# Optimization experiments

Hardware: AMD Instinct MI355X
Metric: run time of the kernel (lower is better)

## Reference

```python
"""Bidirectional hybrid encoder trunk: DEPTH layers, each with parallel head groups
(bidirectional chunked gated DeltaNet | bidirectional Hawk RG-LRU) sharing one combined
input projection and one output projection, followed by a ConvGLU channel mixer and a
Gemma-3n style gated per-layer input embedding, then a final RMSNorm.
Inputs: x (BATCH, SEQ, D_MODEL), p (DEPTH, BATCH, SEQ, PLE_DIM), weights stacked over DEPTH.
Output: (BATCH, SEQ, D_MODEL).
"""
import math
import jax, jax.numpy as jnp
from jax import lax


D_MODEL = 1024
BATCH = 32
SEQ = 2048
DEPTH = 4

D_MIX = D_MODEL
DN_HEADS = 4
DN_HEAD_DIM = 128
DN_WIDTH = DN_HEADS * DN_HEAD_DIM
LRU_WIDTH = D_MIX - DN_WIDTH
LRU_BLOCKS = 8
LRU_BLOCK = LRU_WIDTH // LRU_BLOCKS
LRU_C = 8.0
SHORT_CONV = 4
SHORT_CONV_LEFT = 2
FFN_CONV = 3
FFN_CONV_LEFT = 1
D_FF = 2816
PLE_DIM = 256
CHUNK = 64
EPS = 1e-6

Q_OFF = 0
K_OFF = DN_WIDTH
V_OFF = 2 * DN_WIDTH
Z_OFF = 3 * DN_WIDTH
BETA_OFF = 4 * DN_WIDTH
ALPHA_OFF = BETA_OFF + 2 * DN_HEADS
LX_OFF = ALPHA_OFF + 2 * DN_HEADS
LG_OFF = LX_OFF + LRU_WIDTH
IN_COLS = LG_OFF + LRU_WIDTH


def rmsnorm(x, g):
    x32 = x.astype(jnp.float32)
    y = x32 * lax.rsqrt(jnp.mean(x32 * x32, axis=-1, keepdims=True) + EPS)
    return (y * g.astype(jnp.float32)).astype(x.dtype)


def l2norm(x):
    x32 = x.astype(jnp.float32)
    return (x32 * lax.rsqrt(jnp.sum(x32 * x32, axis=-1, keepdims=True) + EPS)).astype(x.dtype)


def dwconv(x, w, left):
    k = w.shape[0]
    s = x.shape[1]
    xp = jnp.pad(x, ((0, 0), (left, k - 1 - left), (0, 0)))
    out = xp[:, 0:s] * w[0]
    for j in range(1, k):
        out = out + xp[:, j:j + s] * w[j]
    return out


def flip(t):
    return jnp.flip(t, axis=1)


def gated_delta_chunked(q, k, v, g, beta):
    B, S, H, Dk = q.shape
    Dv = v.shape[-1]
    N = S // CHUNK
    f32 = jnp.float32

    def chunks(t):
        t = t.astype(f32).reshape((B, N, CHUNK) + t.shape[2:])
        return jnp.moveaxis(t, 3, 1)

    qc = chunks(q) * (Dk ** -0.5)
    kc, vc, gc, bc = chunks(k), chunks(v), chunks(g), chunks(beta)
    gcum = jnp.cumsum(gc, axis=-1)
    idx = jnp.arange(CHUNK)
    incl = idx[:, None] >= idx[None, :]
    strict = idx[:, None] > idx[None, :]
    decay = jnp.exp(jnp.where(incl, gcum[..., :, None] - gcum[..., None, :], -jnp.inf))
    kb = kc * bc[..., None]
    a_mat = jnp.where(strict, jnp.einsum('bhnid,bhnjd->bhnij', kb, kc) * decay, 0.0)
    rhs = jnp.concatenate([vc * bc[..., None], kb * jnp.exp(gcum)[..., None]], axis=-1)
    sol = lax.linalg.triangular_solve(a_mat, rhs, left_side=True, lower=True, unit_diagonal=True)
    u, w = sol[..., :Dv], sol[..., Dv:]
    attn = jnp.einsum('bhnid,bhnjd->bhnij', qc, kc) * decay
    glast = gcum[..., -1:]
    q_dec = qc * jnp.exp(gcum)[..., None]
    k_dec = kc * jnp.exp(glast - gcum)[..., None]
    cdec = jnp.exp(glast[..., 0])
    xs = tuple(jnp.moveaxis(t, 2, 0) for t in (q_dec, k_dec, w, u, attn, cdec))

    def step(state, inp):
        qd, kd, wi, ui, ai, cd = inp
        v_new = ui - jnp.einsum('bhcd,bhde->bhce', wi, state)
        o = jnp.einsum('bhcd,bhde->bhce', qd, state) + jnp.einsum('bhij,bhje->bhie', ai, v_new)
        state = state * cd[..., None, None] + jnp.einsum('bhcd,bhce->bhde', kd, v_new)
        return state, o

    state0 = jnp.zeros((B, H, Dk, Dv), f32)
    _, o = lax.scan(step, state0, xs)
    o = jnp.transpose(o, (1, 0, 3, 2, 4)).reshape(B, S, H, Dv)
    return o.astype(v.dtype)


def rglru(x, wa, ba, wx, bx, lam):
    B, S, W = x.shape
    xr = x.reshape(B, S, LRU_BLOCKS, LRU_BLOCK)
    r = jax.nn.sigmoid(jnp.einsum('bsnc,ncd->bsnd', xr, wa).reshape(B, S, W) + ba)
    ig = jax.nn.sigmoid(jnp.einsum('bsnc,ncd->bsnd', xr, wx).reshape(B, S, W) + bx)
    log_a = -LRU_C * r.astype(jnp.float32) * jax.nn.softplus(-lam.astype(jnp.float32))
    a = jnp.exp(log_a)
    b = jnp.sqrt(-jnp.expm1(2.0 * log_a)) * (ig * x).astype(jnp.float32)

    def combine(e1, e2):
        a1, b1 = e1
        a2, b2 = e2
        return a1 * a2, a2 * b1 + b2

    _, h = lax.associative_scan(combine, (a, b), axis=1)
    return h.astype(x.dtype)


def setup_inputs(seed: int = 0) -> dict:
    key = jax.random.key(seed)
    ks = iter(jax.random.split(key, 32))
    f32 = jnp.float32

    def nrm(shape, scale):
        return scale * jax.random.normal(next(ks), shape, f32)

    def gain(shape):
        return 1.0 + nrm(shape, 0.02)

    L, H = DEPTH, DN_HEADS
    x = nrm((BATCH, SEQ, D_MODEL), 1.0)
    p = nrm((DEPTH, BATCH, SEQ, PLE_DIM), 1.0)
    norm1_g = gain((L, D_MODEL))
    w_in = nrm((L, D_MODEL, IN_COLS), D_MODEL ** -0.5)
    dn_conv_w = nrm((L, SHORT_CONV, 3 * DN_WIDTH), SHORT_CONV ** -0.5)
    dn_a_log = jnp.log(jax.random.uniform(next(ks), (L, 2, H), f32, 1.0, 16.0))
    dt = jnp.exp(jax.random.uniform(next(ks), (L, 2, H), f32, math.log(1e-3), math.log(1e-1)))
    dn_dt_bias = dt + jnp.log(-jnp.expm1(-dt))
    dn_norm_g = gain((L, DN_HEAD_DIM))
    lru_conv_w = nrm((L, SHORT_CONV, LRU_WIDTH), SHORT_CONV ** -0.5)
    lru_conv_b = nrm((L, LRU_WIDTH), 0.02)
    lru_wa = nrm((L, 2, LRU_BLOCKS, LRU_BLOCK, LRU_BLOCK), LRU_BLOCK ** -0.5)
    lru_ba = nrm((L, 2, LRU_WIDTH), 0.02)
    lru_wx = nrm((L, 2, LRU_BLOCKS, LRU_BLOCK, LRU_BLOCK), LRU_BLOCK ** -0.5)
    lru_bx = nrm((L, 2, LRU_WIDTH), 0.02)
    a0 = jax.random.uniform(next(ks), (L, 2, LRU_WIDTH), f32, 0.9, 0.999) ** (1.0 / LRU_C)
    lru_lambda = jnp.log(a0) - jnp.log1p(-a0)
    lru_norm_g = gain((L, LRU_WIDTH))
    w_out = nrm((L, D_MIX, D_MODEL), D_MIX ** -0.5)
    norm2_g = gain((L, D_MODEL))
    ffn_wg = nrm((L, D_MODEL, D_FF), D_MODEL ** -0.5)
    ffn_wu = nrm((L, D_MODEL, D_FF), D_MODEL ** -0.5)
    ffn_conv_w = nrm((L, FFN_CONV, D_FF), FFN_CONV ** -0.5)
    ffn_conv_b = nrm((L, D_FF), 0.02)
    ffn_wd = nrm((L, D_FF, D_MODEL), D_FF ** -0.5)
    ple_norm_g = gain((L, D_MODEL))
    ple_wg = nrm((L, D_MODEL, D_MODEL), D_MODEL ** -0.5)
    ple_bg = nrm((L, D_MODEL), 0.02)
    ple_wp = nrm((L, PLE_DIM, D_MODEL), PLE_DIM ** -0.5)
    final_g = gain((D_MODEL,))
    return {'x': x, 'p': p, 'norm1_g': norm1_g, 'w_in': w_in, 'dn_conv_w': dn_conv_w,
            'dn_a_log': dn_a_log, 'dn_dt_bias': dn_dt_bias, 'dn_norm_g': dn_norm_g,
            'lru_conv_w': lru_conv_w, 'lru_conv_b': lru_conv_b, 'lru_wa': lru_wa, 'lru_ba': lru_ba,
            'lru_wx': lru_wx, 'lru_bx': lru_bx, 'lru_lambda': lru_lambda, 'lru_norm_g': lru_norm_g,
            'w_out': w_out, 'norm2_g': norm2_g, 'ffn_wg': ffn_wg, 'ffn_wu': ffn_wu,
            'ffn_conv_w': ffn_conv_w, 'ffn_conv_b': ffn_conv_b, 'ffn_wd': ffn_wd,
            'ple_norm_g': ple_norm_g, 'ple_wg': ple_wg, 'ple_bg': ple_bg, 'ple_wp': ple_wp,
            'final_g': final_g}


def reference(x, p, norm1_g, w_in, dn_conv_w, dn_a_log, dn_dt_bias, dn_norm_g,
              lru_conv_w, lru_conv_b, lru_wa, lru_ba, lru_wx, lru_bx, lru_lambda, lru_norm_g,
              w_out, norm2_g, ffn_wg, ffn_wu, ffn_conv_w, ffn_conv_b, ffn_wd,
              ple_norm_g, ple_wg, ple_bg, ple_wp, final_g):
    B, S, _ = x.shape
    H, Dh = DN_HEADS, DN_HEAD_DIM
    r = x
    for i in range(DEPTH):
        h = rmsnorm(r, norm1_g[i])
        proj = h @ w_in[i]
        qkv = jax.nn.silu(dwconv(proj[..., Q_OFF:Z_OFF], dn_conv_w[i], SHORT_CONV_LEFT))
        q = l2norm(qkv[..., Q_OFF:K_OFF].reshape(B, S, H, Dh))
        k = l2norm(qkv[..., K_OFF:V_OFF].reshape(B, S, H, Dh))
        v = qkv[..., V_OFF:Z_OFF].reshape(B, S, H, Dh)
        z = proj[..., Z_OFF:BETA_OFF].reshape(B, S, H, Dh)
        beta = jax.nn.sigmoid(proj[..., BETA_OFF:ALPHA_OFF].reshape(B, S, 2, H))
        alpha = proj[..., ALPHA_OFF:LX_OFF].reshape(B, S, 2, H).astype(jnp.float32)
        g = -jnp.exp(dn_a_log[i].astype(jnp.float32)) * jax.nn.softplus(alpha + dn_dt_bias[i].astype(jnp.float32))
        o_f = gated_delta_chunked(q, k, v, g[:, :, 0], beta[:, :, 0])
        o_b = flip(gated_delta_chunked(flip(q), flip(k), flip(v), flip(g[:, :, 1]), flip(beta[:, :, 1])))
        dn_out = (rmsnorm(o_f + o_b, dn_norm_g[i]) * jax.nn.silu(z)).reshape(B, S, DN_WIDTH)
        xc = dwconv(proj[..., LX_OFF:LG_OFF], lru_conv_w[i], SHORT_CONV_LEFT) + lru_conv_b[i]
        h_f = rglru(xc, lru_wa[i, 0], lru_ba[i, 0], lru_wx[i, 0], lru_bx[i, 0], lru_lambda[i, 0])
        h_b = flip(rglru(flip(xc), lru_wa[i, 1], lru_ba[i, 1], lru_wx[i, 1], lru_bx[i, 1], lru_lambda[i, 1]))
        lru_out = rmsnorm(jax.nn.gelu(proj[..., LG_OFF:IN_COLS]) * (h_f + h_b), lru_norm_g[i])
        r = r + jnp.concatenate([dn_out, lru_out], axis=-1) @ w_out[i]
        h2 = rmsnorm(r, norm2_g[i])
        gate = dwconv(h2 @ ffn_wg[i], ffn_conv_w[i], FFN_CONV_LEFT) + ffn_conv_b[i]
        r = r + (jax.nn.gelu(gate) * (h2 @ ffn_wu[i])) @ ffn_wd[i]
        pg = jax.nn.sigmoid(rmsnorm(r, ple_norm_g[i]) @ ple_wg[i] + ple_bg[i])
        r = r + pg * (p[i] @ ple_wp[i])
    return rmsnorm(r, final_g)
```

## Files before the change

kernel.hip:

```cpp
#include <hip/hip_runtime.h>
#include <hip/hip_cooperative_groups.h>
#include <cstdio>
#include <cstdint>
namespace cg = cooperative_groups;

#define LAS __attribute__((address_space(3)))
typedef unsigned short bf16_t;
typedef short bf16x8 __attribute__((ext_vector_type(8)));
typedef short s16x4 __attribute__((ext_vector_type(4)));
typedef float f32x2 __attribute__((ext_vector_type(2)));
typedef float f32x4 __attribute__((ext_vector_type(4)));
typedef float f32x16 __attribute__((ext_vector_type(16)));
typedef unsigned u32x4 __attribute__((ext_vector_type(4)));
typedef unsigned u32x2 __attribute__((ext_vector_type(2)));
typedef __bf16 bfx2_t __attribute__((ext_vector_type(2)));

constexpr int M_TOK = 65536, DM = 1024, SEQ = 2048, NB = 32, NL = 4;
constexpr int FF = 2816, PLE = 256, INC = 3088;
constexpr float EPS = 1e-6f;

constexpr size_t MiB = 1u << 20;
constexpr size_t WS_SS = 0;
constexpr size_t WS_WIN = 4 * MiB;
constexpr size_t WS_WOUT = WS_WIN + 26 * MiB;
// ... 380 lines not shown
          tr_item(src, 64, 64, dst, 64, nullptr, RmId(), scr, sub, lane); }
    }
    const float* x = pin(pt, I_X); bf16_t* rb = (bf16_t*)(ws + WS_RB); u64* ss0 = (u64*)(ws + WS_SSP);
    for (int m = gw; m < M_TOK; m += NGW) { const f32x4* xr = (const f32x4*)(x + (size_t)m * DM) + lane; u32x2* o = (u32x2*)(rb + (size_t)m * DM) + lane; float s = 0.f;
#pragma unroll
        for (int j = 0; j < 4; ++j) { const f32x4 v = xr[64 * j]; s += (v[0] * v[0] + v[1] * v[1]) + (v[2] * v[2] + v[3] * v[3]); o[64 * j] = pk4(v); }
#pragma unroll
        for (int o2 = 1; o2 < 64; o2 <<= 1) s += __shfl_xor(s, o2);
        if (lane == 0) ss0[m] = ss_fix(s); }
}

__device__ __forceinline__ void lru_wave(PT pt, LAS unsigned char* wl, int wi, int layer, int lane) {
    asm volatile("" : "+v"(lane));
    unsigned char* ws = pws(pt);
    const int dq = wi & 3, n = (wi >> 2) & 7, dir = (wi >> 5) & 1, b = wi >> 6;
    const int fr = lane & 15, fq = lane >> 4;
    LAS unsigned char* XC = wl; LAS float* CW = (LAS float*)(wl + 2048);
#pragma unroll
    for (int tap = 0; tap < 4; ++tap) CW[tap * 64 + lane] = pin(pt, I_LCW)[((size_t)layer * 4 + tap) * 512 + 64 * n + lane];
    CW[256 + lane] = pin(pt, I_LCB)[(size_t)layer * 512 + 64 * n + lane];
    const bf16_t* wbase = (const bf16_t*)(ws + WS_WAT) + ((((size_t)layer * 2 + dir) * 8 + n) * 2) * 4096;
    bf16x8 Ba[2], Bx[2];
#pragma unroll
    for (int ks = 0; ks < 2; ++ks) { Ba[ks] = *(const bf16x8*)(wbase + (16 * dq + fr) * 64 + 32 * ks + 8 * fq); Bx[ks] = *(const bf16x8*)(wbase + 4096 + (16 * dq + fr) * 64 + 32 * ks + 8 * fq); }
    const int dch = 64 * n + 16 * dq + fr; const size_t pidx = ((size_t)layer * 2 + dir) * 512 + dch;
    const float ba = pin(pt, I_LBA)[pidx], bx = pin(pt, I_LBX)[pidx], sp8 = 8.0f * softplus_f(-pin(pt, I_LAM)[pidx]);
    const bf16_t* plx = (const bf16_t*)(ws + WS_PLX) + (size_t)b * SEQ * 512 + 64 * n;
    bf16_t* hout = (bf16_t*)(ws + (dir ? WS_HB : WS_HF)) + (size_t)b * SEQ * 512 + dch;
    const int ti = lane >> 2, cq = lane & 3;
    LDS_FENCE();
    float hprev = 0.f;
    for (int sc = 0; sc < 128; ++sc) {
        { const int tt = dir ? (SEQ - 1 - (16 * sc + ti)) : (16 * sc + ti);
          f32x4 xa[4];
#pragma unroll
          for (int q = 0; q < 4; ++q) xa[q] = *(const LAS f32x4*)(CW + 256 + 16 * cq + 4 * q);
#pragma unroll
          for (int tap = 0; tap < 4; ++tap) { const int t2 = tt + tap - 2;
              if (t2 >= 0 && t2 < SEQ) { const u32x4 x0 = *(const u32x4*)(plx + (size_t)t2 * 512 + 16 * cq), x1 = *(const u32x4*)(plx + (size_t)t2 * 512 + 16 * cq + 8);
                  const f32x4 w0 = *(const LAS f32x4*)(CW + tap * 64 + 16 * cq), w1 = *(const LAS f32x4*)(CW + tap * 64 + 16 * cq + 4), w2 = *(const LAS f32x4*)(CW + tap * 64 + 16 * cq + 8), w3 = *(const LAS f32x4*)(CW + tap * 64 + 16 * cq + 12);
                  xa[0][0] += w0[0] * bflo(x0.x); xa[0][1] += w0[1] * bfhi(x0.x); xa[0][2] += w0[2] * bflo(x0.y); xa[0][3] += w0[3] * bfhi(x0.y);
                  xa[1][0] += w1[0] * bflo(x0.z); xa[1][1] += w1[1] * bfhi(x0.z); xa[1][2] += w1[2] * bflo(x0.w); xa[1][3] += w1[3] * bfhi(x0.w);
                  xa[2][0] += w2[0] * bflo(x1.x); xa[2][1] += w2[1] * bfhi(x1.x); xa[2][2] += w2[2] * bflo(x1.y); xa[2][3] += w2[3] * bfhi(x1.y);
                  xa[3][0] += w3[0] * bflo(x1.z); xa[3][1] += w3[1] * bfhi(x1.z); xa[3][2] += w3[2] * bflo(x1.w); xa[3][3] += w3[3] * bfhi(x1.w); } }
          u32x4 o0, o1; o0.x = pk2(xa[0][0], xa[0][1]); o0.y = pk2(xa[0][2], xa[0][3]); o0.z = pk2(xa[1][0], xa[1][1]); o0.w = pk2(xa[1][2], xa[1][3]);
          o1.x = pk2(xa[2][0], xa[2][1]); o1.y = pk2(xa[2][2], xa[2][3]); o1.z = pk2(xa[3][0], xa[3][1]); o1.w = pk2(xa[3][2], xa[3][3]);
          *(LAS u32x4*)(XC + swz64(ti, 16 * cq)) = o0; *(LAS u32x4*)(XC + swz64(ti, 16 * cq + 8)) = o1; }
        LDS_FENCE();
        const bf16x8 A0 = *(const LAS bf16x8*)(XC + swz64(fr, 8 * fq)), A1 = *(const LAS bf16x8*)(XC + swz64(fr, 32 + 8 * fq));
        f32x4 ca = {0.f, 0.f, 0.f, 0.f}, cx = {0.f, 0.f, 0.f, 0.f};
        ca = MFMA16(A0, Ba[0], ca); ca = MFMA16(A1, Ba[1], ca); cx = MFMA16(A0, Bx[0], cx); cx = MFMA16(A1, Bx[1], cx);
        float Ac[4], Hc[4];
#pragma unroll
        for (int jj = 0; jj < 4; ++jj) { const float xv = bf2f(*(const LAS unsigned short*)(XC + swz64(4 * fq + jj, 16 * dq + fr)));
            const float r = sigm(ca[jj] + ba), ig = sigm(cx[jj] + bx), a = fexp(-r * sp8);
            const float bt = sqrtf(fmaxf(1.0f - a * a, 0.f)) * ig * xv;
            Hc[jj] = jj ? (a * Hc[jj - 1] + bt) : bt; Ac[jj] = jj ? (a * Ac[jj - 1]) : a; }
        LDS_FENCE();
        float A = Ac[3], Bv = Hc[3];
        { const float A1s = __shfl_up(A, 16), B1s = __shfl_up(Bv, 16); if (fq >= 1) { Bv = A * B1s + Bv; A = A * A1s; } }
        { const float A2s = __shfl_up(A, 32), B2s = __shfl_up(Bv, 32); if (fq >= 2) { Bv = A * B2s + Bv; A = A * A2s; } }
        float Ae = __shfl_up(A, 16), Be = __shfl_up(Bv, 16); if (fq == 0) { Ae = 1.f; Be = 0.f; }
        const float hin = Ae * hprev + Be;
        float hv[4];
#pragma unroll
        for (int jj = 0; jj < 4; ++jj) hv[jj] = Ac[jj] * hin + Hc[jj];
        hprev = __shfl(hv[3], 48 + fr);
#pragma unroll
        for (int jj = 0; jj < 4; ++jj) { const int i = 4 * fq + jj; const int t2 = dir ? (SEQ - 1 - (16 * sc + i)) : (16 * sc + i);
            hout[(size_t)t2 * 512] = (bf16_t)(pk2(hv[jj], 0.f) & 0xffffu); }
    }
}

constexpr int DP_BUF0 = 0, DP_BUF1 = 49152, DP_KL = 49152, DP_QL = 49152 + 16384, DP_VL = 49152 + 32768, DP_VEC = 98304;
__device__ __forceinline__ void dp_item(PT pt, LAS unsigned char* lds, int item, int layer, int tid, int lane, int w) {
    asm volatile("" : "+v"(tid)); lane = tid & 63; asm volatile("" : "+s"(w));
    unsigned char* ws = pws(pt);
    const int b = item >> 7, h = (item >> 5) & 3, n = item & 31;
    const size_t rowbase = (size_t)b * SEQ + 64 * n;
    LAS float* VEC = (LAS float*)(lds + DP_VEC);
    __syncthreads();
    { const int i = tid >> 3, c = tid & 7; const int t = 64 * n + i; const size_t R = rowbase + i;
      const bf16_t* pq = (const bf16_t*)(ws + WS_PQKV);
#pragma unroll 1
      for (int mat = 0; mat < 3; ++mat) { const int colb = mat * 512 + h * 128 + 16 * c;
          f32x4 a[4] = {{0.f, 0.f, 0.f, 0.f}, {0.f, 0.f, 0.f, 0.f}, {0.f, 0.f, 0.f, 0.f}, {0.f, 0.f, 0.f, 0.f}};
#pragma unroll
          for (int tap = 0; tap < 4; ++tap) { const int t2 = t + tap - 2;
              if (t2 >= 0 && t2 < SEQ) { const bf16_t* xp = pq + (R + tap - 2) * 1536 + colb; const u32x4 x0 = *(const u32x4*)xp, x1 = *(const u32x4*)(xp + 8);
                  const float* wp = pin(pt, I_DNCW) + ((size_t)layer * 4 + tap) * 1536 + colb; const f32x4 w0 = *(const f32x4*)wp, w1 = *(const f32x4*)(wp + 4), w2 = *(const f32x4*)(wp + 8), w3 = *(const f32x4*)(wp + 12);
                  a[0][0] += w0[0] * bflo(x0.x); a[0][1] += w0[1] * bfhi(x0.x); a[0][2] += w0[2] * bflo(x0.y); a[0][3] += w0[3] * bfhi(x0.y);
                  a[1][0] += w1[0] * bflo(x0.z); a[1][1] += w1[1] * bfhi(x0.z); a[1][2] += w1[2] * bflo(x0.w); a[1][3] += w1[3] * bfhi(x0.w);
                  a[2][0] += w2[0] * bflo(x1.x); a[2][1] += w2[1] * bfhi(x1.x); a[2][2] += w2[2] * bflo(x1.y); a[2][3] += w2[3] * bfhi(x1.y);
                  a[3][0] += w3[0] * bflo(x1.z); a[3][1] += w3[1] * bfhi(x1.z); a[3][2] += w3[2] * bflo(x1.w); a[3][3] += w3[3] * bfhi(x1.w); } }
          float ssq = 0.f;
#pragma unroll
          for (int q = 0; q < 4; ++q)
#pragma unroll
              for (int e = 0; e < 4; ++e) { const float v = a[q][e]; const float s = v * sigm(v); a[q][e] = s; ssq += s * s; }
          float scale = 1.f;
          if (mat < 2) { ssq += __shfl_xor(ssq, 1); ssq += __shfl_xor(ssq, 2); ssq += __shfl_xor(ssq, 4); scale = rsqrtf(ssq + EPS); if (mat == 0) scale *= 0.08838834764831845f; }
          u32x4 o0, o1; o0.x = pk2(a[0][0] * scale, a[0][1] * scale); o0.y = pk2(a[0][2] * scale, a[0][3] * scale); o0.z = pk2(a[1][0] * scale, a[1][1] * scale); o0.w = pk2(a[1][2] * scale, a[1][3] * scale);
          o1.x = pk2(a[2][0] * scale, a[2][1] * scale); o1.y = pk2(a[2][2] * scale, a[2][3] * scale); o1.z = pk2(a[3][0] * scale, a[3][1] * scale); o1.w = pk2(a[3][2] * scale, a[3][3] * scale);
          const int lbase = (mat == 0) ? DP_QL : (mat == 1 ? DP_KL : DP_VL);
          *(LAS u32x4*)(lds + lbase + swz128(i, 16 * c)) = o0; *(LAS u32x4*)(lds + lbase + swz128(i, 16 * c + 8)) = o1;
          if (mat < 2) { bf16_t* gp = (bf16_t*)(ws + (mat == 0 ? WS_QH : WS_KH)) + R * 512 + h * 128 + 16 * c; *(u32x4*)gp = o0; *(u32x4*)(gp + 8) = o1; } }
    }
    if (w == 0) {
        const float* gp = (const float*)(ws + WS_GATES) + (rowbase + lane) * 16;
        const float bF = sigm(gp[h]), bB = sigm(gp[4 + h]);
        float gF = -expf(pin(pt, I_ALOG)[layer * 8 + h]) * softplus_f(gp[8 + h] + pin(pt, I_DTB)[layer * 8 + h]);
        float gB = -expf(pin(pt, I_ALOG)[layer * 8 + 4 + h]) * softplus_f(gp[12 + h] + pin(pt, I_DTB)[layer * 8 + 4 + h]);
#pragma unroll
        for (int off = 1; off < 64; off <<= 1) { const float v = __shfl_up(gF, off); if (lane >= off) gF += v; const float u = __shfl_down(gB, off); if (lane + off < 64) gB += u; }
        const float glF = __shfl(gF, 63), glB = __shfl(gB, 0);
        VEC[lane] = bF; VEC[64 + lane] = gF; VEC[128 + lane] = bB; VEC[192 + lane] = gB;
        float* v0 = (float*)(ws + WS_VEC) + (size_t)item * 256; float* v1 = v0 + (size_t)4096 * 256;
        v0[lane] = bF; v0[64 + lane] = fexp(gF); v0[128 + lane] = fexp(glF - gF); if (lane == 0) v0[192] = fexp(glF);
        v1[lane] = bB; v1[64 + lane] = fexp(gB); v1[128 + lane] = fexp(glB - gB); if (lane == 0) v1[192] = fexp(glB);
    }
    __syncthreads();
    { const int e = tid >> 2, jq = tid & 3; unsigned vv[8];
#pragma unroll
      for (int p = 0; p < 8; ++p) { const unsigned lo = *(const LAS unsigned short*)(lds + DP_VL + swz128(16 * jq + 2 * p, e)), hi = *(const LAS unsigned short*)(lds + DP_VL + swz128(16 * jq + 2 * p + 1, e)); vv[p] = lo | (hi << 16); }
      bf16_t* gp = (bf16_t*)(ws + WS_VT) + (size_t)item * 8192 + e * 64 + 16 * jq;
      *(u32x4*)gp = (u32x4){vv[0], vv[1], vv[2], vv[3]}; *(u32x4*)(gp + 8) = (u32x4){vv[4], vv[5], vv[6], vv[7]}; }
    const int r32 = lane & 31, hi = lane >> 5;
    { const int kind = w >> 2, q = w & 3, ta = q >> 1, tb = q & 1;
      f32x16 acc; for (int r = 0; r < 16; ++r) acc[r] = 0.f;
      const int bbase = kind ? DP_QL : DP_KL;
#pragma unroll
      for (int ks = 0; ks < 8; ++ks) { const bf16x8 av = *(const LAS bf16x8*)(lds + DP_KL + swz128(32 * ta + r32, 16 * ks + 8 * hi)), bv = *(const LAS bf16x8*)(lds + bbase + swz128(32 * tb + r32, 16 * ks + 8 * hi)); acc = MFMA32(av, bv, acc); }
      const int gb = 32 * tb + r32;
#pragma unroll
      for (int dir = 0; dir < 2; ++dir) { const LAS float* bet = VEC + dir * 128; const LAS float* gc = VEC + dir * 128 + 64;
          const float gcl = gc[gb], betl = bet[gb];
#pragma unroll
          for (int g = 0; g < 4; ++g) { const int ga0 = 32 * ta + 8 * g + 4 * hi; const f32x4 gca = *(const LAS f32x4*)(gc + ga0), bea = *(const LAS f32x4*)(bet + ga0);
              if (kind == 0) { f32x4 xv, yv, pv;
#pragma unroll
                  for (int jj = 0; jj < 4; ++jj) { const int ga = ga0 + jj; const float kk = acc[4 * g + jj];
                      const bool mx = dir ? (gb < ga) : (gb > ga), my = dir ? (ga < gb) : (ga > gb);
                      xv[jj] = mx ? (-betl * kk * fexp(gcl - gca[jj])) : 0.f; yv[jj] = my ? (-bea[jj] * kk * fexp(gca[jj] - gcl)) : 0.f; pv[jj] = (ga == gb) ? 1.f : 0.f; }
                  LAS unsigned char* bb = lds + DP_BUF0 + dir * 24576 + swz64(gb, ga0);
                  *(LAS u32x2*)bb = pk4(xv); *(LAS u32x2*)(bb + 8192) = pk4(yv); *(LAS u32x2*)(bb + 16384) = pk4(pv);
              } else { f32x4 av4;
#pragma unroll
                  for (int jj = 0; jj < 4; ++jj) { const int ga = ga0 + jj; const bool ma = dir ? (gb <= ga) : (gb >= ga); av4[jj] = ma ? (acc[4 * g + jj] * fexp(gcl - gca[jj])) : 0.f; }
                  *(u32x2*)((bf16_t*)(ws + WS_AT) + ((size_t)dir * 4096 + item) * 4096 + gb * 64 + ga0) = pk4(av4); } } }
    }
    __syncthreads();
    { const int dir = w >> 2, q = w & 3, ti = q >> 1, tj = q & 1;
      f32x16 pacc; for (int r = 0; r < 16; ++r) pacc[r] = (32 * tj + crow(r, hi) == 32 * ti + r32) ? 1.f : 0.f;
#pragma unroll 1
      for (int rd = 0; rd < 6; ++rd) { LAS unsigned char* cur = lds + ((rd & 1) ? DP_BUF1 : DP_BUF0) + dir * 24576; LAS unsigned char* nxt = lds + ((rd & 1) ? DP_BUF0 : DP_BUF1) + dir * 24576;
          bf16x8 xf[4], yf[4], pf[4];
#pragma unroll
          for (int ks = 0; ks < 4; ++ks) { xf[ks] = *(const LAS bf16x8*)(cur + swz64(32 * ti + r32, 16 * ks + 8 * hi)); yf[ks] = *(const LAS bf16x8*)(cur + 8192 + swz64(32 * tj + r32, 16 * ks + 8 * hi)); pf[ks] = *(const LAS bf16x8*)(cur + 16384 + swz64(32 * ti + r32, 16 * ks + 8 * hi)); }
#pragma unroll
          for (int ks = 0; ks < 4; ++ks) pacc = MFMA32(yf[ks], pf[ks], pacc);
          if (rd < 5) { f32x16 xa, ya; for (int r = 0; r < 16; ++r) { xa[r] = 0.f; ya[r] = 0.f; }
#pragma unroll
              for (int ks = 0; ks < 4; ++ks) { xa = MFMA32(yf[ks], xf[ks], xa); ya = MFMA32(xf[ks], yf[ks], ya); }
#pragma unroll
              for (int g = 0; g < 4; ++g) { const int c0 = 8 * g + 4 * hi;
                  *(LAS u32x2*)(nxt + swz64(32 * ti + r32, 32 * tj + c0)) = pk4((f32x4){xa[4 * g], xa[4 * g + 1], xa[4 * g + 2], xa[4 * g + 3]});
                  *(LAS u32x2*)(nxt + 8192 + swz64(32 * tj + r32, 32 * ti + c0)) = pk4((f32x4){ya[4 * g], ya[4 * g + 1], ya[4 * g + 2], ya[4 * g + 3]});
                  *(LAS u32x2*)(nxt + 16384 + swz64(32 * ti + r32, 32 * tj + c0)) = pk4((f32x4){pacc[4 * g], pacc[4 * g + 1], pacc[4 * g + 2], pacc[4 * g + 3]}); }
              __syncthreads(); } }
      bf16_t* tg = (bf16_t*)(ws + WS_TM) + ((size_t)dir * 4096 + item) * 4096 + (32 * ti + r32) * 64 + 32 * tj + 4 * hi;
#pragma unroll
      for (int g = 0; g < 4; ++g) *(u32x2*)(tg + 8 * g) = pk4((f32x4){pacc[4 * g], pacc[4 * g + 1], pacc[4 * g + 2], pacc[4 * g + 3]});
    }
}

constexpr int DR_K = 0, DR_Q = 16384, DR_KT = 32768, DR_VT = 49152, DR_T = 65536, DR_A = 73728, DR_VEC = 81920, DR_PRIV = 83968;
__device__ __forceinline__ void dr_item(PT pt, LAS unsigned char* lds, int item, int tid, int lane, int w) {
    asm volatile("" : "+v"(tid)); lane = tid & 63; asm volatile("" : "+s"(w));
    unsigned char* ws = pws(pt);
    const int dir = item & 1, h = (item >> 1) & 3, b = item >> 3;
    const int fr = lane & 15, fq = lane >> 4, es = 16 * w;
    LAS unsigned char* ST = lds + DR_PRIV + w * 8192; LAS unsigned char* RV = ST + 4096; LAS unsigned char* VN2 = ST + 6144;
    const LAS float* VEC = (const LAS float*)(lds + DR_VEC);
    const bf16_t* kh = (const bf16_t*)(ws + WS_KH) + (size_t)b * SEQ * 512 + h * 128;
    const bf16_t* qh = (const bf16_t*)(ws + WS_QH) + (size_t)b * SEQ * 512 + h * 128;
    const int ibase = (b * 4 + h) * 32;
    const bf16_t* vt = (const bf16_t*)(ws + WS_VT) + (size_t)ibase * 8192;
    const bf16_t* tm = (const bf16_t*)(ws + WS_TM) + ((size_t)dir * 4096 + ibase) * 4096;
    const bf16_t* at = (const bf16_t*)(ws + WS_AT) + ((size_t)dir * 4096 + ibase) * 4096;
    const float* vecs = (const float*)(ws + WS_VEC) + ((size_t)dir * 4096 + ibase) * 256;
    bf16_t* og = (bf16_t*)(ws + (dir ? WS_OB : WS_OF)) + (size_t)b * SEQ * 512 + h * 128 + es + fr;
    u32x4 pk[2], pq[2], pv[2], ptm, pa; f32x4 pvec = {0.f, 0.f, 0.f, 0.f};
#define DR_LOAD(nn) do { _Pragma("unroll") for (int u_ = 0; u_ < 2; ++u_) { const int p_ = tid + 512 * u_; \
        pk[u_] = *(const u32x4*)(kh + (size_t)(64 * (nn) + (p_ >> 4)) * 512 + 8 * (p_ & 15)); pq[u_] = *(const u32x4*)(qh + (size_t)(64 * (nn) + (p_ >> 4)) * 512 + 8 * (p_ & 15)); \
        pv[u_] = *(const u32x4*)(vt + (size_t)(nn) * 8192 + p_ * 8); } \
        ptm = *(const u32x4*)(tm + (size_t)(nn) * 4096 + tid * 8); pa = *(const u32x4*)(at + (size_t)(nn) * 4096 + tid * 8); \
        if (tid < 64) pvec = *(const f32x4*)(vecs + (size_t)(nn) * 256 + 4 * tid); } while (0)
#define DR_STORE() do { _Pragma("unroll") for (int u_ = 0; u_ < 2; ++u_) { const int p_ = tid + 512 * u_; const int j_ = p_ >> 4, q_ = p_ & 15; \
        *(LAS u32x4*)(lds + DR_K + swz128(j_, 8 * q_)) = pk[u_]; *(LAS u32x4*)(lds + DR_Q + swz128(j_, 8 * q_)) = pq[u_]; \
        *(LAS unsigned short*)(lds + DR_KT + swz64(8 * q_ + 0, j_)) = (unsigned short)(pk[u_].x & 0xffffu); *(LAS unsigned short*)(lds + DR_KT + swz64(8 * q_ + 1, j_)) = (unsigned short)(pk[u_].x >> 16); \
        *(LAS unsigned short*)(lds + DR_KT + swz64(8 * q_ + 2, j_)) = (unsigned short)(pk[u_].y & 0xffffu); *(LAS unsigned short*)(lds + DR_KT + swz64(8 * q_ + 3, j_)) = (unsigned short)(pk[u_].y >> 16); \
        *(LAS unsigned short*)(lds + DR_KT + swz64(8 * q_ + 4, j_)) = (unsigned short)(pk[u_].z & 0xffffu); *(LAS unsigned short*)(lds + DR_KT + swz64(8 * q_ + 5, j_)) = (unsigned short)(pk[u_].z >> 16); \
        *(LAS unsigned short*)(lds + DR_KT + swz64(8 * q_ + 6, j_)) = (unsigned short)(pk[u_].w & 0xffffu); *(LAS unsigned short*)(lds + DR_KT + swz64(8 * q_ + 7, j_)) = (unsigned short)(pk[u_].w >> 16); \
        *(LAS u32x4*)(lds + DR_VT + swz64(p_ >> 3, 8 * (p_ & 7))) = pv[u_]; } \
        *(LAS u32x4*)(lds + DR_T + swz64(tid >> 3, 8 * (tid & 7))) = ptm; *(LAS u32x4*)(lds + DR_A + swz64(tid >> 3, 8 * (tid & 7))) = pa; \
        if (tid < 64) *(LAS f32x4*)(lds + DR_VEC + 16 * tid) = pvec; } while (0)
    __syncthreads();
    DR_LOAD(dir ? 31 : 0);
    DR_STORE();
#pragma unroll
    for (int q = 0; q < 4; ++q) *(LAS u32x4*)(ST + lane * 64 + q * 16) = (u32x4){0u, 0u, 0u, 0u};
    f32x4 Sacc[8];
#pragma unroll
    for (int d = 0; d < 8; ++d) Sacc[d] = (f32x4){0.f, 0.f, 0.f, 0.f};
    __syncthreads();
#pragma unroll 1
    for (int cc = 0; cc < 32; ++cc) { const int n = dir ? (31 - cc) : cc;
        if (cc + 1 < 32) DR_LOAD(dir ? (30 - cc) : (cc + 1));
        bf16x8 sb[4];
#pragma unroll
        for (int ks = 0; ks < 4; ++ks) sb[ks] = *(const LAS bf16x8*)(ST + swz128(fr, 32 * ks + 8 * fq));
        f32x4 oacc[4];
#pragma unroll
        for (int it = 0; it < 4; ++it) { f32x4 ka = {0.f, 0.f, 0.f, 0.f}, qa = {0.f, 0.f, 0.f, 0.f};
#pragma unroll
            for (int ks = 0; ks < 4; ++ks) { const bf16x8 a1 = *(const LAS bf16x8*)(lds + DR_K + swz128(16 * it + fr, 32 * ks + 8 * fq)), a2 = *(const LAS bf16x8*)(lds + DR_Q + swz128(16 * it + fr, 32 * ks + 8 * fq));
                ka = MFMA16(a1, sb[ks], ka); qa = MFMA16(a2, sb[ks], qa); }
            const int i0 = 16 * it + 4 * fq; const f32x4 be = *(const LAS f32x4*)(VEC + i0), eg = *(const LAS f32x4*)(VEC + 64 + i0);
            const u32x2 vv = *(const LAS u32x2*)(lds + DR_VT + swz64(es + fr, i0));
            f32x4 rh; rh[0] = be[0] * (bflo(vv.x) - eg[0] * ka[0]); rh[1] = be[1] * (bfhi(vv.x) - eg[1] * ka[1]); rh[2] = be[2] * (bflo(vv.y) - eg[2] * ka[2]); rh[3] = be[3] * (bfhi(vv.y) - eg[3] * ka[3]);
            *(LAS u32x2*)(RV + swz64(fr, i0)) = pk4(rh);
            oacc[it] = qa * eg; }
        bf16x8 rb2[2];
#pragma unroll
        for (int ks = 0; ks < 2; ++ks) rb2[ks] = *(const LAS bf16x8*)(RV + swz64(fr, 32 * ks + 8 * fq));
        f32x4 vn[4];
#pragma unroll
        for (int it = 0; it < 4; ++it) { vn[it] = (f32x4){0.f, 0.f, 0.f, 0.f};
#pragma unroll
            for (int ks = 0; ks < 2; ++ks) { const bf16x8 a1 = *(const LAS bf16x8*)(lds + DR_T + swz64(16 * it + fr, 32 * ks + 8 * fq)); vn[it] = MFMA16(a1, rb2[ks], vn[it]); } }
#pragma unroll
        for (int it = 0; it < 4; ++it) { const int i0 = 16 * it + 4 * fq; const f32x4 ed = *(const LAS f32x4*)(VEC + 128 + i0);
            *(LAS u32x2*)(RV + swz64(fr, i0)) = pk4(vn[it]); *(LAS u32x2*)(VN2 + swz64(fr, i0)) = pk4(vn[it] * ed); }
        bf16x8 vb[2], vb2[2];
#pragma unroll
        for (int ks = 0; ks < 2; ++ks) { vb[ks] = *(const LAS bf16x8*)(RV + swz64(fr, 32 * ks + 8 * fq)); vb2[ks] = *(const LAS bf16x8*)(VN2 + swz64(fr, 32 * ks + 8 * fq)); }
#pragma unroll
        for (int it = 0; it < 4; ++it)
#pragma unroll
            for (int ks = 0; ks < 2; ++ks) { const bf16x8 a1 = *(const LAS bf16x8*)(lds + DR_A + swz64(16 * it + fr, 32 * ks + 8 * fq)); oacc[it] = MFMA16(a1, vb[ks], oacc[it]); }
        const float cdec = VEC[192];
#pragma unroll
        for (int dt = 0; dt < 8; ++dt) { Sacc[dt] = Sacc[dt] * cdec;
#pragma unroll
            for (int ks = 0; ks < 2; ++ks) { const bf16x8 a1 = *(const LAS bf16x8*)(lds + DR_KT + swz64(16 * dt + fr, 32 * ks + 8 * fq)); Sacc[dt] = MFMA16(a1, vb2[ks], Sacc[dt]); }
            *(LAS u32x2*)(ST + swz128(fr, 16 * dt + 4 * fq)) = pk4(Sacc[dt]); }
#pragma unroll
        for (int it = 0; it < 4; ++it)
#pragma unroll
            for (int jj = 0; jj < 4; ++jj) og[(size_t)(64 * n + 16 * it + 4 * fq + jj) * 512] = (bf16_t)(pk2(oacc[it][jj], 0.f) & 0xffffu);
        __syncthreads();
        if (cc + 1 < 32) DR_STORE();
        __syncthreads();
    }
#undef DR_LOAD
#undef DR_STORE
}

__device__ __forceinline__ void m2_rows(PT pt, int layer, int gw, int NGW, int lane) {
    asm volatile("" : "+v"(lane));
    unsigned char* ws = pws(pt);
    const bf16_t* of = (const bf16_t*)(ws + WS_OF); const bf16_t* ob = (const bf16_t*)(ws + WS_OB); const bf16_t* pz = (const bf16_t*)(ws + WS_PZ);
    const bf16_t* hf = (const bf16_t*)(ws + WS_HF); const bf16_t* hb = (const bf16_t*)(ws + WS_HB); const bf16_t* plg = (const bf16_t*)(ws + WS_PLG);
    bf16_t* amix = (bf16_t*)(ws + WS_AMIX);
    const float* dng = pin(pt, I_DNG) + layer * 128 + 8 * (lane & 15); const float* lng = pin(pt, I_LNG) + layer * 512 + 8 * lane;
    const f32x4 dg0 = *(const f32x4*)dng, dg1 = *(const f32x4*)(dng + 4), lg0 = *(const f32x4*)lng, lg1 = *(const f32x4*)(lng + 4);
    for (int m = gw; m < M_TOK; m += NGW) { const size_t o = (size_t)m * 512 + 8 * lane;
        const u32x4 a = *(const u32x4*)(of + o), b2 = *(const u32x4*)(ob + o), z = *(const u32x4*)(pz + o);
        const u32x4 c = *(const u32x4*)(hf + o), d = *(const u32x4*)(hb + o), g = *(const u32x4*)(plg + o);
        float v[8], y[8];
        v[0] = bflo(a.x) + bflo(b2.x); v[1] = bfhi(a.x) + bfhi(b2.x); v[2] = bflo(a.y) + bflo(b2.y); v[3] = bfhi(a.y) + bfhi(b2.y);
        v[4] = bflo(a.z) + bflo(b2.z); v[5] = bfhi(a.z) + bfhi(b2.z); v[6] = bflo(a.w) + bflo(b2.w); v[7] = bfhi(a.w) + bfhi(b2.w);
        float s1 = 0.f;
#pragma unroll
        for (int e = 0; e < 8; ++e) s1 += v[e] * v[e];
        s1 += __shfl_xor(s1, 1); s1 += __shfl_xor(s1, 2); s1 += __shfl_xor(s1, 4); s1 += __shfl_xor(s1, 8);
        const float r1 = rsqrtf(s1 * (1.0f / 128.0f) + EPS);
        float zz[8] = {bflo(z.x), bfhi(z.x), bflo(z.y), bfhi(z.y), bflo(z.z), bfhi(z.z), bflo(z.w), bfhi(z.w)};
        float gg[8] = {bflo(g.x), bfhi(g.x), bflo(g.y), bfhi(g.y), bflo(g.z), bfhi(g.z), bflo(g.w), bfhi(g.w)};
        float hh[8] = {bflo(c.x) + bflo(d.x), bfhi(c.x) + bfhi(d.x), bflo(c.y) + bflo(d.y), bfhi(c.y) + bfhi(d.y), bflo(c.z) + bflo(d.z), bfhi(c.z) + bfhi(d.z), bflo(c.w) + bflo(d.w), bfhi(c.w) + bfhi(d.w)};
        float s2 = 0.f;
#pragma unroll
        for (int e = 0; e < 8; ++e) { const float dgv = e < 4 ? dg0[e & 3] : dg1[e & 3]; v[e] = v[e] * r1 * dgv * (zz[e] * sigm(zz[e])); y[e] = gelu_t(gg[e]) * hh[e]; s2 += y[e] * y[e]; }
#pragma unroll
        for (int o2 = 1; o2 < 64; o2 <<= 1) s2 += __shfl_xor(s2, o2);
        const float r2 = rsqrtf(s2 * (1.0f / 512.0f) + EPS);
#pragma unroll
        for (int e = 0; e < 8; ++e) { const float lgv = e < 4 ? lg0[e & 3] : lg1[e & 3]; y[e] = y[e] * r2 * lgv; }
        u32x4 w1, w2; w1.x = pk2(v[0], v[1]); w1.y = pk2(v[2], v[3]); w1.z = pk2(v[4], v[5]); w1.w = pk2(v[6], v[7]);
        w2.x = pk2(y[0], y[1]); w2.y = pk2(y[2], y[3]); w2.z = pk2(y[4], y[5]); w2.w = pk2(y[6], y[7]);
        *(u32x4*)(amix + (size_t)m * 1024 + 8 * lane) = w1; *(u32x4*)(amix + (size_t)m * 1024 + 512 + 8 * lane) = w2; }
}

#ifndef PHMASK
#define PHMASK 0xFFFF
#endif
#ifndef DUPMASK
#define DUPMASK 0
#endif
#define PH(k) _Pragma("unroll 1") for (int rep_ = 0; rep_ < ((((PHMASK >> (k)) & 1) ? 1 : 0) + (((DUPMASK >> (k)) & 1) ? 1 : 0)); ++rep_)
#define RB_ ((bf16_t*)(pws(pt) + WS_RB))
#define RBN_ ((bf16_t*)(pws(pt) + WS_ACT))
#define SS_(k) ((u64*)(pws(pt) + WS_SSP) + (size_t)(k) * M_TOK)
__global__ void __launch_bounds__(512, 2) fwd_kernel(Params P) {
    extern __shared__ __attribute__((aligned(16))) unsigned char lds_raw[];
    LAS unsigned char* lds = (LAS unsigned char*)lds_raw;
    cg::grid_group grid = cg::this_grid();
    const int tid = threadIdx.x, lane = tid & 63, wave = __builtin_amdgcn_readfirstlane(tid >> 6);
    const int G = gridDim.x, bx = blockIdx.x; const int gw = bx * 8 + wave, NGW = G * 8;
    PT pt = (PT)(lds + LDS_BYTES - 256);
    if (tid == 0) {
#pragma unroll
        for (int i = 0; i < 28; ++i) { const unsigned long long v = (unsigned long long)P.in[i]; pt[2 * i] = (unsigned)v; pt[2 * i + 1] = (unsigned)(v >> 32); }
        { const unsigned long long v = (unsigned long long)P.out; pt[56] = (unsigned)v; pt[57] = (unsigned)(v >> 32); }
        { const unsigned long long v = (unsigned long long)P.ws; pt[58] = (unsigned)v; pt[59] = (unsigned)(v >> 32); }
    }
    __syncthreads();

    PH(0) prologue(pt, lds, gw, NGW, lane, wave);
    __syncthreads();
    grid.sync();

#pragma unroll 1
    for (int layer = 0; layer < NL; ++layer) {
        PH(1) { pg8::Gemm g{layer == 0 ? RB_ : RBN_, (const bf16_t*)(pws(pt) + WS_WIN) + (size_t)layer * 3328 * 1024, M_TOK, 2304, 1024}; pg8::StaticOrder S; S.init(M_TOK, 2304, G, bx);
          EpiStore E{SS_(3 * layer), (bf16_t*)(pws(pt) + WS_PQKV), 1536, (bf16_t*)(pws(pt) + WS_PLX), 512, 6, (float*)(pws(pt) + WS_GATES), 8};
          pg8::gemm_phase<EpiStore, pg8::StaticOrder, true, true>(lds, g, S, E);
          int tl = tid; asm volatile("" : "+v"(tl));
          const f32x4* ps = (const f32x4*)(pin(pt, I_P) + (size_t)layer * M_TOK * PLE); u32x2* pd = (u32x2*)(pws(pt) + WS_PB);
          for (size_t i = (size_t)bx * 512 + tl; i < (size_t)M_TOK * PLE / 4; i += (size_t)G * 512) pd[i] = pk4(ps[i]);
          if (layer > 0) { const u32x4* cs = (const u32x4*)RBN_; u32x4* cd = (u32x4*)RB_;
              for (size_t i = (size_t)bx * 512 + tl; i < (size_t)M_TOK * DM / 8; i += (size_t)G * 512) cd[i] = cs[i]; } }
        __syncthreads(); grid.sync();
        PH(2) for (int wi = gw; wi < 2048; wi += NGW) lru_wave(pt, lds + wave * 16384, wi, layer, lane);
        PH(3) for (int it = bx; it < 4096; it += G) dp_item(pt, lds, it, layer, tid, lane, wave);
        __syncthreads(); grid.sync();
        PH(4) for (int it = bx; it < 256; it += G) dr_item(pt, lds, it, tid, lane, wave);
        __syncthreads();
        PH(5) { pg8::Gemm g{RB_, (const bf16_t*)(pws(pt) + WS_WIN) + ((size_t)layer * 3328 + 2304) * 1024, M_TOK, 1024, 1024}; pg8::StaticOrder S; S.init(M_TOK, 1024, G, bx);
          EpiStore E{SS_(3 * layer), (bf16_t*)(pws(pt) + WS_PZ), 512, (bf16_t*)(pws(pt) + WS_PLG), 512, 2, nullptr, 99};
          pg8::gemm_phase<EpiStore, pg8::StaticOrder, true, true>(lds, g, S, E); }
        __syncthreads(); grid.sync();
        PH(6) m2_rows(pt, layer, gw, NGW, lane);
        __syncthreads(); grid.sync();
        PH(7) { pg8::Gemm g{(const bf16_t*)(pws(pt) + WS_AMIX), (const bf16_t*)(pws(pt) + WS_WOUT) + (size_t)layer * DM * DM, M_TOK, 1024, 1024}; pg8::StaticOrder S; S.init(M_TOK, 1024, G, bx);
          EpiResid<0> E{layer == 0 ? pin(pt, I_X) : pout(pt), pout(pt), RB_, SS_(3 * layer + 1), nullptr, nullptr, nullptr};
          pg8::gemm_phase<EpiResid<0>, pg8::StaticOrder, true, true>(lds, g, S, E); }
        __syncthreads(); grid.sync();
        PH(8) { pg8::Gemm g{RB_, (const bf16_t*)(pws(pt) + WS_WG) + (size_t)layer * FF * DM, M_TOK, FF, 1024}; pg8::StaticOrder S; S.init(M_TOK, FF, G, bx);
          EpiStore E{SS_(3 * layer + 1), (bf16_t*)(pws(pt) + WS_G), FF, nullptr, 0, 99, nullptr, 99};
          pg8::gemm_phase<EpiStore, pg8::StaticOrder, true, true>(lds, g, S, E); }
        __syncthreads(); grid.sync();
        PH(9) { pg8::Gemm g{RB_, (const bf16_t*)(pws(pt) + WS_WU) + (size_t)layer * FF * DM, M_TOK, FF, 1024}; pg8::StaticOrder S; S.init(M_TOK, FF, G, bx);
          EpiGlu E{SS_(3 * layer + 1), (const bf16_t*)(pws(pt) + WS_G), pin(pt, I_FCW) + (size_t)layer * 3 * FF, pin(pt, I_FCB) + (size_t)layer * FF, (bf16_t*)(pws(pt) + WS_ACT)};
          pg8::gemm_phase<EpiGlu, pg8::StaticOrder, true, true>(lds, g, S, E); }
        __syncthreads(); grid.sync();
        PH(10) { pg8::Gemm g{(const bf16_t*)(pws(pt) + WS_ACT), (const bf16_t*)(pws(pt) + WS_WD) + (size_t)layer * DM * FF, M_TOK, 1024, FF}; pg8::StaticOrder S; S.init(M_TOK, 1024, G, bx);
          EpiResid<0> E{pout(pt), pout(pt), RB_, SS_(3 * layer + 2), nullptr, nullptr, nullptr};
          pg8::gemm_phase<EpiResid<0>, pg8::StaticOrder, true, true>(lds, g, S, E); }
        __syncthreads();
        PH(11) { pg8::Gemm g{(const bf16_t*)(pws(pt) + WS_PB), (const bf16_t*)(pws(pt) + WS_WP) + (size_t)layer * DM * PLE, M_TOK, 1024, PLE}; pg8::StaticOrder S; S.init(M_TOK, 1024, G, bx);
          EpiStore E{nullptr, (bf16_t*)(pws(pt) + WS_PP), 1024, nullptr, 0, 99, nullptr, 99};
          pg8::gemm_phase<EpiStore, pg8::StaticOrder, true, true>(lds, g, S, E); }
        __syncthreads(); grid.sync();
        PH(12) { pg8::Gemm g{RB_, (const bf16_t*)(pws(pt) + WS_WPG) + (size_t)layer * DM * DM, M_TOK, 1024, 1024}; pg8::StaticOrder S; S.init(M_TOK, 1024, G, bx);
          EpiResid<1> E{pout(pt), pout(pt), RBN_, SS_(3 * layer + 3), SS_(3 * layer + 2), pin(pt, I_PBG) + (size_t)layer * DM, (const bf16_t*)(pws(pt) + WS_PP)};
          pg8::gemm_phase<EpiResid<1>, pg8::StaticOrder, true, true>(lds, g, S, E); }
        __syncthreads(); grid.sync();
    }
    { const u64* ssF = SS_(12); const f32x4* fg = (const f32x4*)pin(pt, I_FING) + lane;
      for (int m = gw; m < M_TOK; m += NGW) { const float s = rs_of(ssF, m); f32x4* xr = (f32x4*)(pout(pt) + (size_t)m * DM) + lane;
#pragma unroll
          for (int j = 0; j < 4; ++j) xr[64 * j] = xr[64 * j] * s * fg[64 * j]; } }
}

extern "C" void kernel_launch(void* const* d_in, const int* in_sizes, int n_in, void* d_out, int out_size, void* d_ws, size_t ws_size, hipStream_t stream) {
    static int grid = 0;
    if (grid == 0) {
        if (n_in != 28 || ws_size < WS_END) { fprintf(stderr, "kernel_launch: unexpected n_in %d or workspace %zu < %zu\n", n_in, ws_size, (size_t)WS_END); grid = -1; return; }
        int dev = 0, cus = 0, per_cu = 0;
        hipGetDevice(&dev); hipDeviceGetAttribute(&cus, hipDeviceAttributeMultiprocessorCount, dev);
        if (hipFuncSetAttribute((const void*)fwd_kernel, hipFuncAttributeMaxDynamicSharedMemorySize, LDS_BYTES) != hipSuccess) fprintf(stderr, "kernel_launch: hipFuncSetAttribute failed\n");
        if (hipOccupancyMaxActiveBlocksPerMultiprocessor(&per_cu, (const void*)fwd_kernel, 512, LDS_BYTES) != hipSuccess || per_cu < 1) { fprintf(stderr, "kernel_launch: occupancy query says %d\n", per_cu); per_cu = 1; }
        (void)hipGetLastError();
        grid = cus * per_cu; if (grid > 256) grid = 256;
    }
    if (grid < 0) return;
    Params p{};
    for (int i = 0; i < 28; ++i) p.in[i] = (const float*)d_in[i];
    p.out = (float*)d_out; p.ws = (unsigned char*)d_ws;
    void* args[] = {&p};
    hipError_t e = hipLaunchCooperativeKernel((const void*)fwd_kernel, dim3(grid), dim3(512), args, LDS_BYTES, stream);
    if (e != hipSuccess) fprintf(stderr, "cooperative launch failed: %s (grid %d)\n", hipGetErrorString(e), grid);
}
```

Before: 14.51 ms.

## Replace cooperative grid.sync with hierarchical per-XCD atomic barrier

Replaces the per-phase cooperative-groups grid syncs with a custom two-level barrier. Blocks first arrive on a per-XCD counter, then the last block of each XCD arrives on a top-level counter, with generation words for release. The barrier words live at the start of the workspace and are zeroed by a memset before each launch. The aim is to cut the cross-die atomic traffic and latency of a flat grid barrier, at the cost of an extra memset, hand-written fence ordering, and a timeout escape that could silently break correctness if it ever fires.

```diff
diff --git a/kernel.hip b/kernel.hip
--- a/kernel.hip
+++ b/kernel.hip
@@ -706,6 +706,74 @@
         *(u32x4*)(amix + (size_t)m * 1024 + 8 * lane) = w1; *(u32x4*)(amix + (size_t)m * 1024 + 512 + 8 * lane) = w2; }
 }
 
+#define XB_TMO      128
+#define XB_XCNT(j)  (256  + 64 * (j))
+#define XB_XSUB(j)  (1280 + 64 * (j))
+#define XB_XGEN(j)  (2304 + 64 * (j))
+#define XB_TOP      3328
+#define XB_TOPGEN   3392
+#define XCD_BAR_WORDS 3456
+#define XB_SPIN_CAP (1u << 18)
+
+__device__ __forceinline__ unsigned xb_ld(unsigned* p)              { return __hip_atomic_load(p, __ATOMIC_RELAXED, __HIP_MEMORY_SCOPE_AGENT); }
+__device__ __forceinline__ unsigned xb_add(unsigned* p, unsigned v) { return __hip_atomic_fetch_add(p, v, __ATOMIC_RELAXED, __HIP_MEMORY_SCOPE_AGENT); }
+__device__ __forceinline__ unsigned xb_xcc_id() { return (unsigned)__builtin_amdgcn_s_getreg((3 << 11) | 20) & 0xFu; }
+#define XB_SPIN(cond, bar) do { unsigned _sp = 0; while (cond) { __builtin_amdgcn_s_sleep(1); \
+    if ((++_sp & 255u) == 0u) { if (xb_ld(&(bar)[XB_TMO])) break; if (_sp > XB_SPIN_CAP) { atomicAdd(&(bar)[XB_TMO], 1u); break; } } } } while (0)
+
+struct XcdBarrier {
+    unsigned* bar; unsigned x;
+    volatile LAS unsigned* st;
+};
+
+__device__ __forceinline__ XcdBarrier xcd_barrier_post(unsigned* bar, volatile LAS unsigned* st) {
+    XcdBarrier b; b.bar = bar; b.x = xb_xcc_id(); b.st = st;
+    if (threadIdx.x == 0) (void)xb_add(&bar[XB_XCNT(b.x)], 1u);
+    return b;
+}
+__device__ __forceinline__ void xcd_barrier_complete(unsigned* bar, unsigned x, unsigned& nloc, unsigned& nx) {
+    const unsigned G = gridDim.x * gridDim.y * gridDim.z;
+    unsigned sum, cnt, mine, sp = 0u;
+    for (;;) {
+        sum = 0u; cnt = 0u; mine = 0u;
+#pragma unroll
+        for (unsigned j = 0; j < 16; ++j) { const unsigned c = xb_ld(&bar[XB_XCNT(j)]); sum += c; cnt += (c > 0u) ? 1u : 0u; mine = (j == x) ? c : mine; }
+        if (sum == G) break;
+        __builtin_amdgcn_s_sleep(1);
+        if ((++sp & 255u) == 0u) { if (xb_ld(&bar[XB_TMO])) break; if (sp > XB_SPIN_CAP) { atomicAdd(&bar[XB_TMO], 1u); break; } }
+    }
+    nloc = mine > 0u ? mine : 1u; nx = cnt > 0u ? cnt : 1u;
+}
+
+__device__ __forceinline__ void xcd_barrier(const XcdBarrier& b) {
+    asm volatile("s_waitcnt vmcnt(0)" ::: "memory");
+    __syncthreads();
+    if (threadIdx.x == 0) {
+        unsigned* bar = b.bar;
+        __builtin_amdgcn_s_waitcnt(0);
+        unsigned nloc = b.st[0], nx = b.st[1];
+        if (nloc == 0u) { xcd_barrier_complete(bar, b.x, nloc, nx); b.st[0] = nloc; b.st[1] = nx; }
+        const unsigned old = xb_add(&bar[XB_XSUB(b.x)], 1u);
+        const unsigned gen = old / nloc;
+        if (old + 1u == (gen + 1u) * nloc) {
+            __builtin_amdgcn_fence(__ATOMIC_RELEASE, "agent");
+            asm volatile("s_waitcnt vmcnt(0)" ::: "memory");
+            const unsigned og = xb_add(&bar[XB_TOP], 1u);
+            const unsigned tg = og / nx;
+            if (og + 1u == (tg + 1u) * nx) xb_add(&bar[XB_TOPGEN], 1u);
+            else XB_SPIN(xb_ld(&bar[XB_TOPGEN]) == tg, bar);
+            __builtin_amdgcn_fence(__ATOMIC_ACQUIRE, "agent");
+            xb_add(&bar[XB_XGEN(b.x)], 1u);
+            asm volatile("s_waitcnt vmcnt(0)" ::: "memory");
+        } else {
+            XB_SPIN(xb_ld(&bar[XB_XGEN(b.x)]) == gen, bar);
+            __builtin_amdgcn_fence(__ATOMIC_ACQUIRE, "agent");
+            asm volatile("s_waitcnt vmcnt(0)" ::: "memory");
+        }
+    }
+    __syncthreads();
+}
+
 #ifndef PHMASK
 #define PHMASK 0xFFFF
 #endif
@@ -713,6 +781,7 @@
 #define DUPMASK 0
 #endif
 #define PH(k) _Pragma("unroll 1") for (int rep_ = 0; rep_ < ((((PHMASK >> (k)) & 1) ? 1 : 0) + (((DUPMASK >> (k)) & 1) ? 1 : 0)); ++rep_)
+#define GRID_BAR() do { XcdBarrier b_; b_.bar = (unsigned*)pws(pt); b_.x = xb_xcc_id(); b_.st = (volatile LAS unsigned*)(lds + LDS_BYTES - 512); xcd_barrier(b_); } while (0)
 #define RB_ ((bf16_t*)(pws(pt) + WS_RB))
 #define RBN_ ((bf16_t*)(pws(pt) + WS_ACT))
 #define SS_(k) ((u64*)(pws(pt) + WS_SSP) + (size_t)(k) * M_TOK)
@@ -723,13 +792,15 @@
     const int tid = threadIdx.x, lane = tid & 63, wave = __builtin_amdgcn_readfirstlane(tid >> 6);
     const int G = gridDim.x, bx = blockIdx.x; const int gw = bx * 8 + wave, NGW = G * 8;
     PT pt = (PT)(lds + LDS_BYTES - 256);
-    if (tid == 0) {
+    volatile LAS unsigned* xst = (volatile LAS unsigned*)(lds + LDS_BYTES - 512);
+    if (tid == 0) { xst[0] = 0u; xst[1] = 0u;
 #pragma unroll
         for (int i = 0; i < 28; ++i) { const unsigned long long v = (unsigned long long)P.in[i]; pt[2 * i] = (unsigned)v; pt[2 * i + 1] = (unsigned)(v >> 32); }
         { const unsigned long long v = (unsigned long long)P.out; pt[56] = (unsigned)v; pt[57] = (unsigned)(v >> 32); }
         { const unsigned long long v = (unsigned long long)P.ws; pt[58] = (unsigned)v; pt[59] = (unsigned)(v >> 32); }
     }
     __syncthreads();
+    (void)xcd_barrier_post((unsigned*)P.ws, xst);
 
     PH(0) prologue(pt, lds, gw, NGW, lane, wave);
     __syncthreads();
@@ -745,30 +816,30 @@
           for (size_t i = (size_t)bx * 512 + tl; i < (size_t)M_TOK * PLE / 4; i += (size_t)G * 512) pd[i] = pk4(ps[i]);
           if (layer > 0) { const u32x4* cs = (const u32x4*)RBN_; u32x4* cd = (u32x4*)RB_;
               for (size_t i = (size_t)bx * 512 + tl; i < (size_t)M_TOK * DM / 8; i += (size_t)G * 512) cd[i] = cs[i]; } }
-        __syncthreads(); grid.sync();
+        GRID_BAR();
         PH(2) for (int wi = gw; wi < 2048; wi += NGW) lru_wave(pt, lds + wave * 16384, wi, layer, lane);
         PH(3) for (int it = bx; it < 4096; it += G) dp_item(pt, lds, it, layer, tid, lane, wave);
-        __syncthreads(); grid.sync();
+        GRID_BAR();
         PH(4) for (int it = bx; it < 256; it += G) dr_item(pt, lds, it, tid, lane, wave);
         __syncthreads();
         PH(5) { pg8::Gemm g{RB_, (const bf16_t*)(pws(pt) + WS_WIN) + ((size_t)layer * 3328 + 2304) * 1024, M_TOK, 1024, 1024}; pg8::StaticOrder S; S.init(M_TOK, 1024, G, bx);
           EpiStore E{SS_(3 * layer), (bf16_t*)(pws(pt) + WS_PZ), 512, (bf16_t*)(pws(pt) + WS_PLG), 512, 2, nullptr, 99};
           pg8::gemm_phase<EpiStore, pg8::StaticOrder, true, true>(lds, g, S, E); }
-        __syncthreads(); grid.sync();
+        GRID_BAR();
         PH(6) m2_rows(pt, layer, gw, NGW, lane);
-        __syncthreads(); grid.sync();
+        GRID_BAR();
         PH(7) { pg8::Gemm g{(const bf16_t*)(pws(pt) + WS_AMIX), (const bf16_t*)(pws(pt) + WS_WOUT) + (size_t)layer * DM * DM, M_TOK, 1024, 1024}; pg8::StaticOrder S; S.init(M_TOK, 1024, G, bx);
           EpiResid<0> E{layer == 0 ? pin(pt, I_X) : pout(pt), pout(pt), RB_, SS_(3 * layer + 1), nullptr, nullptr, nullptr};
           pg8::gemm_phase<EpiResid<0>, pg8::StaticOrder, true, true>(lds, g, S, E); }
-        __syncthreads(); grid.sync();
+        GRID_BAR();
         PH(8) { pg8::Gemm g{RB_, (const bf16_t*)(pws(pt) + WS_WG) + (size_t)layer * FF * DM, M_TOK, FF, 1024}; pg8::StaticOrder S; S.init(M_TOK, FF, G, bx);
           EpiStore E{SS_(3 * layer + 1), (bf16_t*)(pws(pt) + WS_G), FF, nullptr, 0, 99, nullptr, 99};
           pg8::gemm_phase<EpiStore, pg8::StaticOrder, true, true>(lds, g, S, E); }
-        __syncthreads(); grid.sync();
+        GRID_BAR();
         PH(9) { pg8::Gemm g{RB_, (const bf16_t*)(pws(pt) + WS_WU) + (size_t)layer * FF * DM, M_TOK, FF, 1024}; pg8::StaticOrder S; S.init(M_TOK, FF, G, bx);
           EpiGlu E{SS_(3 * layer + 1), (const bf16_t*)(pws(pt) + WS_G), pin(pt, I_FCW) + (size_t)layer * 3 * FF, pin(pt, I_FCB) + (size_t)layer * FF, (bf16_t*)(pws(pt) + WS_ACT)};
           pg8::gemm_phase<EpiGlu, pg8::StaticOrder, true, true>(lds, g, S, E); }
-        __syncthreads(); grid.sync();
+        GRID_BAR();
         PH(10) { pg8::Gemm g{(const bf16_t*)(pws(pt) + WS_ACT), (const bf16_t*)(pws(pt) + WS_WD) + (size_t)layer * DM * FF, M_TOK, 1024, FF}; pg8::StaticOrder S; S.init(M_TOK, 1024, G, bx);
           EpiResid<0> E{pout(pt), pout(pt), RB_, SS_(3 * layer + 2), nullptr, nullptr, nullptr};
           pg8::gemm_phase<EpiResid<0>, pg8::StaticOrder, true, true>(lds, g, S, E); }
@@ -776,11 +847,11 @@
         PH(11) { pg8::Gemm g{(const bf16_t*)(pws(pt) + WS_PB), (const bf16_t*)(pws(pt) + WS_WP) + (size_t)layer * DM * PLE, M_TOK, 1024, PLE}; pg8::StaticOrder S; S.init(M_TOK, 1024, G, bx);
           EpiStore E{nullptr, (bf16_t*)(pws(pt) + WS_PP), 1024, nullptr, 0, 99, nullptr, 99};
           pg8::gemm_phase<EpiStore, pg8::StaticOrder, true, true>(lds, g, S, E); }
-        __syncthreads(); grid.sync();
+        GRID_BAR();
         PH(12) { pg8::Gemm g{RB_, (const bf16_t*)(pws(pt) + WS_WPG) + (size_t)layer * DM * DM, M_TOK, 1024, 1024}; pg8::StaticOrder S; S.init(M_TOK, 1024, G, bx);
           EpiResid<1> E{pout(pt), pout(pt), RBN_, SS_(3 * layer + 3), SS_(3 * layer + 2), pin(pt, I_PBG) + (size_t)layer * DM, (const bf16_t*)(pws(pt) + WS_PP)};
           pg8::gemm_phase<EpiResid<1>, pg8::StaticOrder, true, true>(lds, g, S, E); }
-        __syncthreads(); grid.sync();
+        GRID_BAR();
     }
     { const u64* ssF = SS_(12); const f32x4* fg = (const f32x4*)pin(pt, I_FING) + lane;
       for (int m = gw; m < M_TOK; m += NGW) { const float s = rs_of(ssF, m); f32x4* xr = (f32x4*)(pout(pt) + (size_t)m * DM) + lane;
@@ -800,6 +871,7 @@
         grid = cus * per_cu; if (grid > 256) grid = 256;
     }
     if (grid < 0) return;
+    if (hipMemsetAsync(d_ws, 0, 16384, stream) != hipSuccess) { fprintf(stderr, "kernel_launch: memset of the barrier words failed\n"); return; }
     Params p{};
     for (int i = 0; i < 28; ++i) p.in[i] = (const float*)d_in[i];
     p.out = (float*)d_out; p.ws = (unsigned char*)d_ws;
```

Measured after the change: 13.81 ms. 4.8% less time.
